# Kernel optimization log

Hardware: AMD Instinct MI355X
Metric: run time of the kernel (lower is better)

The kernel has to match this reference:

```python
import functools
import jax, jax.numpy as jnp
from jax import lax

D_MODEL = 2048
BATCH = 2
SEQ = 4096
DEPTH = 1
DEC_BATCH = 8
DEC_SEQ = 16
PAST_LEN = 1024

CHUNK = 64
HEAD_DIM = 64
RWKV_WIDTH = D_MODEL // 2
FOX_WIDTH = D_MODEL - RWKV_WIDTH
RWKV_HEADS = RWKV_WIDTH // HEAD_DIM
FOX_HEADS = FOX_WIDTH // HEAD_DIM
DECAY_LORA = 64
AAA_LORA = 64
GATE_LORA = 160
RWKV_PROJ = 3 * RWKV_WIDTH + DECAY_LORA + AAA_LORA + GATE_LORA
FOX_PROJ = 3 * FOX_WIDTH + FOX_HEADS + FOX_WIDTH
P_TOTAL = RWKV_PROJ + FOX_PROJ
D_FF = 4 * D_MODEL
Q_BLOCK = 128
ALPHA = (2 * DEPTH) ** 0.25
BETA = (8 * DEPTH) ** -0.25
LN_EPS = 1e-5
GN_EPS = 64e-5
RMS_EPS = 1e-6
ATTN_SCALE = HEAD_DIM ** -0.5


def layer_norm(x, g, b):
    xf = x.astype(jnp.float32)
    mu = jnp.mean(xf, -1, keepdims=True)
    var = jnp.mean(jnp.square(xf - mu), -1, keepdims=True)
    return ((xf - mu) * lax.rsqrt(var + LN_EPS) * g + b).astype(x.dtype)


def token_shift(p, prev, mu):
    p_prev = jnp.concatenate([prev.astype(p.dtype), p[:, :-1]], axis=1)
    return p + (p_prev - p) * mu


def rwkv7_mixer(ps, s0, w0, w2, a0, a2, g2, k_k, k_a, r_k, lnx_g, lnx_b):
    B, T, _ = ps.shape
    f32 = jnp.float32
    o1, o2, o3 = RWKV_WIDTH, 2 * RWKV_WIDTH, 3 * RWKV_WIDTH
    o4 = o3 + DECAY_LORA
    o5 = o4 + AAA_LORA
    r, k, v = ps[..., :o1], ps[..., o1:o2], ps[..., o2:o3]
    xw, xa, xg = ps[..., o3:o4], ps[..., o4:o5], ps[..., o5:]
    hs = (B, T, RWKV_HEADS, HEAD_DIM)
    wlog = -jax.nn.softplus(-(w0 + jnp.tanh(xw) @ w2).astype(f32)) - 0.5
    decay = jnp.exp(-jnp.exp(wlog)).reshape(hs)
    a_lr = jax.nn.sigmoid((a0 + xa @ a2).astype(f32))
    g = jax.nn.sigmoid(xg) @ g2
    kk = (k * k_k).astype(f32).reshape(hs)
    kk = kk / jnp.maximum(jnp.sqrt(jnp.sum(kk * kk, -1, keepdims=True)), 1e-12)
    k_h = (k.astype(f32) * (1.0 + (a_lr - 1.0) * k_a)).reshape(hs)
    a_h = a_lr.reshape(hs)
    r_h = r.astype(f32).reshape(hs)
    v_h = v.astype(f32).reshape(hs)

    def step(S, inp):
        r_t, w_t, k_t, v_t, a_t, b_t = inp
        sa = jnp.einsum('bhvk,bhk->bhv', S, a_t)
        S = S * w_t[:, :, None, :] + sa[..., None] * b_t[:, :, None, :] + v_t[..., None] * k_t[:, :, None, :]
        return S, jnp.einsum('bhvk,bhk->bhv', S, r_t)

    seqs = tuple(jnp.moveaxis(z, 1, 0) for z in (r_h, decay, k_h, v_h, -kk, kk * a_h))
    s_final, y = lax.scan(step, s0.astype(f32), seqs)
    y = jnp.moveaxis(y, 0, 1)
    mu = jnp.mean(y, -1, keepdims=True)
    var = jnp.mean(jnp.square(y - mu), -1, keepdims=True)
    yn = ((y - mu) * lax.rsqrt(var + GN_EPS)).reshape(B, T, RWKV_WIDTH) * lnx_g + lnx_b
    bonus = jnp.sum(r_h * k_h * r_k, -1, keepdims=True) * v_h
    out = (yn + bonus.reshape(B, T, RWKV_WIDTH)) * g
    return out.astype(ps.dtype), s_final


def fox_prompt_attention(q, k, v, logf):
    B, T, H, Dh = q.shape
    nb = T // Q_BLOCK
    f32 = jnp.float32
    c = jnp.cumsum(logf, axis=1)
    cT = jnp.moveaxis(c, -1, 1)
    kf = k.astype(f32)
    vf = v.astype(f32)
    qb = (q.astype(f32) * ATTN_SCALE).reshape(B, nb, Q_BLOCK, H, Dh).transpose(1, 0, 2, 3, 4)
    cb = c.reshape(B, nb, Q_BLOCK, H).transpose(1, 0, 3, 2)
    kpos = jnp.arange(T)

    def block(args):
        i, q_i, c_i = args
        qpos = i * Q_BLOCK + jnp.arange(Q_BLOCK)
        s = jnp.einsum('bqhd,bkhd->bhqk', q_i, kf) + (c_i[..., :, None] - cT[..., None, :])
        s = jnp.where(kpos[None, :] <= qpos[:, None], s, -jnp.inf)
        p = jax.nn.softmax(s, axis=-1)
        return jnp.einsum('bhqk,bkhd->bqhd', p, vf)

    o = lax.map(block, (jnp.arange(nb), qb, cb))
    return o.transpose(1, 0, 2, 3, 4).reshape(B, T, H, Dh)


def fox_sample_attention(q, k, v, logf, cache_k, cache_v, cache_logf):
    B, T, H, Dh = q.shape
    P = cache_k.shape[1]
    f32 = jnp.float32
    k_all = jnp.concatenate([cache_k.astype(f32), k.astype(f32)], axis=1)
    v_all = jnp.concatenate([cache_v.astype(f32), v.astype(f32)], axis=1)
    c = jnp.cumsum(jnp.concatenate([cache_logf.astype(f32), logf], axis=1), axis=1)
    cT = jnp.moveaxis(c, -1, 1)
    s = jnp.einsum('bqhd,bkhd->bhqk', q.astype(f32) * ATTN_SCALE, k_all) + (cT[..., P:, None] - cT[..., None, :])
    qpos = P + jnp.arange(T)
    kpos = jnp.arange(P + T)
    s = jnp.where(kpos[None, :] <= qpos[:, None], s, -jnp.inf)
    p = jax.nn.softmax(s, axis=-1)
    return jnp.einsum('bhqk,bkhd->bqhd', p, v_all)


def hybrid_layer(x, shift_prev, s0, fox_attn, w_in, rwkv_mu, rwkv_w0, rwkv_w2, rwkv_a0, rwkv_a2, rwkv_g2,
                 rwkv_k_k, rwkv_k_a, rwkv_r_k, rwkv_lnx_g, rwkv_lnx_b, fox_b_f, fox_out_g, w_o,
                 ln1_g, ln1_b, w_up, w_down, ln2_g, ln2_b):
    B, T, _ = x.shape
    f32 = jnp.float32
    proj = x @ w_in
    p_rwkv = proj[..., :RWKV_PROJ]
    p_fox = proj[..., RWKV_PROJ:]
    ps = token_shift(p_rwkv, shift_prev, rwkv_mu)
    y_r, s_new = rwkv7_mixer(ps, s0, rwkv_w0, rwkv_w2, rwkv_a0, rwkv_a2, rwkv_g2,
                             rwkv_k_k, rwkv_k_a, rwkv_r_k, rwkv_lnx_g, rwkv_lnx_b)
    hs = (B, T, FOX_HEADS, HEAD_DIM)
    q = p_fox[..., :FOX_WIDTH].reshape(hs)
    k = p_fox[..., FOX_WIDTH:2 * FOX_WIDTH].reshape(hs)
    v = p_fox[..., 2 * FOX_WIDTH:3 * FOX_WIDTH].reshape(hs)
    f_logit = p_fox[..., 3 * FOX_WIDTH:3 * FOX_WIDTH + FOX_HEADS]
    og = p_fox[..., 3 * FOX_WIDTH + FOX_HEADS:]
    logf = jax.nn.log_sigmoid((f_logit + fox_b_f).astype(f32))
    o = fox_attn(q, k, v, logf)
    o = o * lax.rsqrt(jnp.mean(jnp.square(o), -1, keepdims=True) + RMS_EPS)
    y_f = (o.reshape(B, T, FOX_WIDTH) * fox_out_g * jax.nn.sigmoid(og.astype(f32))).astype(x.dtype)
    mix = jnp.concatenate([y_r, y_f], axis=-1) @ w_o
    h = layer_norm(ALPHA * x + mix, ln1_g, ln1_b)
    ffn = jnp.square(jax.nn.relu(h @ w_up)) @ w_down
    out = layer_norm(ALPHA * h + ffn, ln2_g, ln2_b)
    return out, k, v, logf, s_new, p_rwkv[:, -1:]


def setup_inputs(seed: int = 0) -> dict:
    key = jax.random.key(seed)
    ks = iter(jax.random.split(key, 40))
    f32 = jnp.float32

    def nrm(shape, scale):
        return scale * jax.random.normal(next(ks), shape, f32)

    w0_base = jnp.tile(jnp.linspace(-6.0, -1.0, HEAD_DIM, dtype=f32), RWKV_HEADS)
    return {
        'x_prompt': nrm((BATCH, SEQ, D_MODEL), 1.0),
        'x_sample': nrm((DEC_BATCH, DEC_SEQ, D_MODEL), 1.0),
        'cache_fox_k': nrm((DEPTH, DEC_BATCH, PAST_LEN, FOX_HEADS, HEAD_DIM), 1.0),
        'cache_fox_v': nrm((DEPTH, DEC_BATCH, PAST_LEN, FOX_HEADS, HEAD_DIM), 1.0),
        'cache_fox_logf': jax.nn.log_sigmoid(3.0 + nrm((DEPTH, DEC_BATCH, PAST_LEN, FOX_HEADS), 0.5)),
        'state_rwkv_wkv': nrm((DEPTH, DEC_BATCH, RWKV_HEADS, HEAD_DIM, HEAD_DIM), 0.3),
        'state_rwkv_shift': nrm((DEPTH, DEC_BATCH, 1, RWKV_PROJ), 1.0),
        'w_in': nrm((DEPTH, D_MODEL, P_TOTAL), D_MODEL ** -0.5),
        'rwkv_mu': jax.random.uniform(next(ks), (DEPTH, RWKV_PROJ), f32),
        'rwkv_w0': w0_base + nrm((DEPTH, RWKV_WIDTH), 0.1),
        'rwkv_w2': nrm((DEPTH, DECAY_LORA, RWKV_WIDTH), 0.1 * DECAY_LORA ** -0.5),
        'rwkv_a0': nrm((DEPTH, RWKV_WIDTH), 0.1),
        'rwkv_a2': nrm((DEPTH, AAA_LORA, RWKV_WIDTH), 0.5 * AAA_LORA ** -0.5),
        'rwkv_g2': nrm((DEPTH, GATE_LORA, RWKV_WIDTH), GATE_LORA ** -0.5),
        'rwkv_k_k': 0.85 + nrm((DEPTH, RWKV_WIDTH), 0.02),
        'rwkv_k_a': 1.0 + nrm((DEPTH, RWKV_WIDTH), 0.02),
        'rwkv_r_k': -0.04 + nrm((DEPTH, RWKV_HEADS, HEAD_DIM), 0.01),
        'rwkv_lnx_g': 1.0 + nrm((DEPTH, RWKV_WIDTH), 0.02),
        'rwkv_lnx_b': nrm((DEPTH, RWKV_WIDTH), 0.02),
        'fox_b_f': 3.0 + nrm((DEPTH, FOX_HEADS), 0.5),
        'fox_out_g': 1.0 + nrm((DEPTH, FOX_WIDTH), 0.02),
        'w_o': nrm((DEPTH, D_MODEL, D_MODEL), BETA * D_MODEL ** -0.5),
        'ln1_g': 1.0 + nrm((DEPTH, D_MODEL), 0.02),
        'ln1_b': nrm((DEPTH, D_MODEL), 0.02),
        'w_up': nrm((DEPTH, D_MODEL, D_FF), D_MODEL ** -0.5),
        'w_down': nrm((DEPTH, D_FF, D_MODEL), BETA * D_FF ** -0.5),
        'ln2_g': 1.0 + nrm((DEPTH, D_MODEL), 0.02),
        'ln2_b': nrm((DEPTH, D_MODEL), 0.02),
    }


def reference(x_prompt, x_sample, cache_fox_k, cache_fox_v, cache_fox_logf, state_rwkv_wkv, state_rwkv_shift,
              w_in, rwkv_mu, rwkv_w0, rwkv_w2, rwkv_a0, rwkv_a2, rwkv_g2, rwkv_k_k, rwkv_k_a, rwkv_r_k,
              rwkv_lnx_g, rwkv_lnx_b, fox_b_f, fox_out_g, w_o, ln1_g, ln1_b, w_up, w_down, ln2_g, ln2_b):
    assert x_sample.shape[1] <= CHUNK
    xp, xs = x_prompt, x_sample
    bp = xp.shape[0]
    pk, pv, pf, pS, psh = [], [], [], [], []
    sk, sv, sf, sS, ssh = [], [], [], [], []
    for l in range(DEPTH):
        lw = (w_in[l], rwkv_mu[l], rwkv_w0[l], rwkv_w2[l], rwkv_a0[l], rwkv_a2[l], rwkv_g2[l],
              rwkv_k_k[l], rwkv_k_a[l], rwkv_r_k[l], rwkv_lnx_g[l], rwkv_lnx_b[l], fox_b_f[l], fox_out_g[l],
              w_o[l], ln1_g[l], ln1_b[l], w_up[l], w_down[l], ln2_g[l], ln2_b[l])
        shift0 = jnp.zeros((bp, 1, RWKV_PROJ), xp.dtype)
        s_zero = jnp.zeros((bp, RWKV_HEADS, HEAD_DIM, HEAD_DIM), jnp.float32)
        xp, k_p, v_p, f_p, S_p, sh_p = hybrid_layer(xp, shift0, s_zero, fox_prompt_attention, *lw)
        fox_s = functools.partial(fox_sample_attention, cache_k=cache_fox_k[l], cache_v=cache_fox_v[l],
                                  cache_logf=cache_fox_logf[l])
        xs, k_s, v_s, f_s, S_s, sh_s = hybrid_layer(xs, state_rwkv_shift[l], state_rwkv_wkv[l], fox_s, *lw)
        pk.append(k_p); pv.append(v_p); pf.append(f_p); pS.append(S_p); psh.append(sh_p)
        sk.append(k_s); sv.append(v_s); sf.append(f_s); sS.append(S_s); ssh.append(sh_s)
    return (xp, xs,
            jnp.stack(pk), jnp.stack(pv), jnp.stack(pf), jnp.stack(pS), jnp.stack(psh),
            jnp.stack(sk), jnp.stack(sv), jnp.stack(sf), jnp.stack(sS), jnp.stack(ssh))
```

## Files before the change

### kernel.hip

```cpp
#include <hip/hip_runtime.h>
#include <hip/hip_cooperative_groups.h>
#include <cstdio>
#include <cstdint>
namespace pg8 {
#define PG8_LAS __attribute__((address_space(3)))
typedef unsigned short bf16_t;
typedef short bf16x8 __attribute__((ext_vector_type(8)));
typedef float f32x4 __attribute__((ext_vector_type(4)));
typedef unsigned u32x4 __attribute__((ext_vector_type(4)));
constexpr int BM = 256, BK = 64, HALF = 128, HTB = HALF * BK * 2  , STAGE_BYTES = 8 * HTB, NXCD = 8, WGM = 8;

__host__ __device__ __forceinline__ int lds_byte(int r, int c) { const int st = (r >> 4) * 2 + (c >> 5), rr = r & 15, cc = c & 31, ob = rr * 64 + cc * 2; return st * 1024 + (ob ^ (((ob >> 9) & 1) << 5)); }
__host__ __device__ __forceinline__ void stage_rc(int b, int& R, int& C) { const int st = b / 1024, sb = b % 1024, swz = sb ^ (((sb >> 9) & 1) << 5); R = (st >> 1) * 16 + swz / 64; C = (st & 1) * 32 + (swz % 64) / 2; }
__host__ __device__ __forceinline__ int perm32(int rho) { const int n = rho >> 4, i = rho & 15; return 8 * (i >> 2) + 4 * n + (i & 3); }

struct Unit { int pm, pn, k0, nt, smp; };
struct Gemm { const bf16_t* A; const bf16_t* Bt; int M, N, K; };

struct StaticOrder {
    int nM, nN, nwg, G, c, ntk;
    __host__ __device__ void init(int M, int N, int K, int G_, int c_) { nM = M / BM; nN = N / BM; nwg = nM * nN; G = G_; c = c_; ntk = K / BK; }
    __host__ __device__ bool next(int i, Unit& u) const {
        const long L = (long)i * G + c; if (L >= nwg) return false;
        int wgid = (int)L; { const int q = nwg / NXCD, r = nwg % NXCD, xcd = wgid % NXCD, off = wgid / NXCD; wgid = (xcd < r ? xcd * (q + 1) : r * (q + 1) + (xcd - r) * q) + off; }
// ... 229 lines not shown
    __device__ __forceinline__ void operator()(const f32x4 (&acc)[2][2][4][2], const Unit& u, int wr, int wc, int fr, int fq) const {
        const int row0 = u.pm * BM + wr * 64 + fr;
        const int cb = u.pn * BM + wc * 32 + 8 * fq;
        rows<0>(acc, row0, cb); rows<1>(acc, row0, cb); rows<2>(acc, row0, cb); rows<3>(acc, row0, cb);
        rows<4>(acc, row0, cb); rows<5>(acc, row0, cb); rows<6>(acc, row0, cb); rows<7>(acc, row0, cb);
    }
};

struct EpiLora {
    static constexpr bool PERM = true, AFTER_DRAIN = false;
    float* W; bf16_t *ALR, *G; const float *w0, *a0;
    template <int REG> __device__ __forceinline__ void one(const f32x4 x0, const f32x4 x1, const int row, const int c0) const {
        if (REG == 0) {
            const f32x4 v0 = x0 + *(const f32x4*)(w0 + c0), v1 = x1 + *(const f32x4*)(w0 + c0 + 4);
            f32x4 r0, r1;
#pragma unroll
            for (int j = 0; j < 4; ++j) {
                const float p0 = v0[j], p1 = v1[j];
                const float l0 = fminf(p0, 0.f) - __logf(1.0f + __expf(-fabsf(p0))) - 0.5f, l1 = fminf(p1, 0.f) - __logf(1.0f + __expf(-fabsf(p1))) - 0.5f;
                r0[j] = __expf(-__expf(l0)); r1[j] = __expf(-__expf(l1));
            }
            float* o = W + (size_t)row * 1024 + c0; *(f32x4*)o = r0; *(f32x4*)(o + 4) = r1;
        } else if (REG == 1) {
            const f32x4 v0 = x0 + *(const f32x4*)(a0 + c0 - 1024), v1 = x1 + *(const f32x4*)(a0 + c0 - 1020);
            f32x4 a, b;
#pragma unroll
            for (int j = 0; j < 4; ++j) { a[j] = sigmoidf_(v0[j]); b[j] = sigmoidf_(v1[j]); }
            u32x4 w; w.x = cvt_pk_bf16(a[0], a[1]); w.y = cvt_pk_bf16(a[2], a[3]); w.z = cvt_pk_bf16(b[0], b[1]); w.w = cvt_pk_bf16(b[2], b[3]);
            *(u32x4*)(ALR + (size_t)row * 1024 + (c0 - 1024)) = w;
        } else {
            u32x4 w; w.x = cvt_pk_bf16(x0[0], x0[1]); w.y = cvt_pk_bf16(x0[2], x0[3]); w.z = cvt_pk_bf16(x1[0], x1[1]); w.w = cvt_pk_bf16(x1[2], x1[3]);
            *(u32x4*)(G + (size_t)row * 1024 + (c0 - 2048)) = w;
        }
    }
    template <int I, int REG> __device__ __forceinline__ void rows(const f32x4 (&acc)[2][2][4][2], const int row0, const int cb) const {
        constexpr int ai = I >> 2, m = I & 3;
        const int row = row0 + ai * HALF + m * 16;
        if (row < MR) { one<REG>(acc[ai][0][m][0], acc[ai][0][m][1], row, cb); one<REG>(acc[ai][1][m][0], acc[ai][1][m][1], row, cb + HALF); }
    }
    template <int REG> __device__ __forceinline__ void all(const f32x4 (&acc)[2][2][4][2], const int row0, const int cb) const {
        rows<0, REG>(acc, row0, cb); rows<1, REG>(acc, row0, cb); rows<2, REG>(acc, row0, cb); rows<3, REG>(acc, row0, cb);
        rows<4, REG>(acc, row0, cb); rows<5, REG>(acc, row0, cb); rows<6, REG>(acc, row0, cb); rows<7, REG>(acc, row0, cb);
    }
    __device__ __forceinline__ void operator()(const f32x4 (&acc)[2][2][4][2], const Unit& u, int wr, int wc, int fr, int fq) const {
        const int row0 = u.pm * BM + wr * 64 + fr;
        const int cb = u.pn * BM + wc * 32 + 8 * fq;
        const int reg = __builtin_amdgcn_readfirstlane(u.pn >> 2);
        if (reg == 0) all<0>(acc, row0, cb); else if (reg == 1) all<1>(acc, row0, cb); else all<2>(acc, row0, cb);
    }
};

struct EpiRes {
    static constexpr bool PERM = true, AFTER_DRAIN = false;
    const float* basep; float* Z; float* slab; int KC;
    __device__ __forceinline__ void operator()(const f32x4 (&acc)[2][2][4][2], const Unit& u, int wr, int wc, int fr, int fq) const {
        if (u.smp) {
            float* sp = slab + (size_t)(u.k0 / KC) * (128 * DM) + (size_t)(wr * 64 + fr) * DM + u.pn * BM + wc * 32 + 8 * fq;
#pragma unroll
            for (int m = 0; m < 4; ++m)
#pragma unroll
                for (int bj = 0; bj < 2; ++bj) { *(f32x4*)(sp + (size_t)m * 16 * DM + bj * HALF) = acc[0][bj][m][0]; *(f32x4*)(sp + (size_t)m * 16 * DM + bj * HALF + 4) = acc[0][bj][m][1]; }
            return;
        }
        const int row0 = u.pm * BM + wr * 64 + fr;
#pragma unroll
        for (int ai = 0; ai < 2; ++ai)
#pragma unroll
            for (int m = 0; m < 4; ++m) {
                const int row = row0 + ai * HALF + m * 16;
                const float* bp = basep + (size_t)row * DM;
                float* zp = Z + (size_t)row * DM;
#pragma unroll
                for (int bj = 0; bj < 2; ++bj) {
                    const int c0 = u.pn * BM + bj * HALF + wc * 32 + 8 * fq;
                    const f32x4 x0 = *(const f32x4*)(bp + c0), x1 = *(const f32x4*)(bp + c0 + 4);
                    *(f32x4*)(zp + c0) = x0 * ALPHA_RES + acc[ai][bj][m][0]; *(f32x4*)(zp + c0 + 4) = x1 * ALPHA_RES + acc[ai][bj][m][1];
                }
            }
    }
};

struct EpiUp {
    static constexpr bool PERM = true, AFTER_DRAIN = false;
    bf16_t* U;
    __device__ __forceinline__ void operator()(const f32x4 (&acc)[2][2][4][2], const Unit& u, int wr, int wc, int fr, int fq) const {
        const int row0 = u.pm * BM + wr * 64 + fr;
#pragma unroll
        for (int ai = 0; ai < 2; ++ai)
#pragma unroll
            for (int m = 0; m < 4; ++m) {
                bf16_t* rowp = U + (size_t)(row0 + ai * HALF + m * 16) * DFF + u.pn * BM + wc * 32 + 8 * fq;
#pragma unroll
                for (int bj = 0; bj < 2; ++bj) {
                    f32x4 v0 = acc[ai][bj][m][0], v1 = acc[ai][bj][m][1];
#pragma unroll
                    for (int j = 0; j < 4; ++j) { const float a = fmaxf(v0[j], 0.f), b = fmaxf(v1[j], 0.f); v0[j] = a * a; v1[j] = b * b; }
                    u32x4 w; w.x = cvt_pk_bf16(v0[0], v0[1]); w.y = cvt_pk_bf16(v0[2], v0[3]); w.z = cvt_pk_bf16(v1[0], v1[1]); w.w = cvt_pk_bf16(v1[2], v1[3]);
                    *(u32x4*)(rowp + bj * HALF) = w;
                }
            }
    }
};

__device__ __forceinline__ float wave_sum(float v) {
#pragma unroll
    for (int o = 1; o < 64; o <<= 1) v += __shfl_xor(v, o);
    return v;
}
__device__ __forceinline__ float wave_max(float v) {
#pragma unroll
    for (int o = 1; o < 64; o <<= 1) v = fmaxf(v, __shfl_xor(v, o));
    return v;
}
__device__ __forceinline__ float red32(float v) {
#pragma unroll
    for (int o = 1; o < 32; o <<= 1) v += __shfl_xor(v, o);
    return v;
}
template <int CTRL> __device__ __forceinline__ float dpp_add(float x) {
    return x + __builtin_bit_cast(float, __builtin_amdgcn_update_dpp(0, __builtin_bit_cast(int, x), CTRL, 0xf, 0xf, false));
}
__device__ __forceinline__ float row16_sum(float x) {
    x = dpp_add<0xB1>(x); x = dpp_add<0x4E>(x); x = dpp_add<0x141>(x); x = dpp_add<0x140>(x); return x;
}

__device__ __forceinline__ void p0_transpose_item(const float* __restrict__ W, int K, int N, bf16_t* __restrict__ WT, LAS float* scr, int item, int lane) {
    const int nblk = (N + 31) >> 5, kb = item / nblk, nb = item - kb * nblk, k0 = 64 * kb, n0 = 32 * nb;
    const int kr = lane >> 3, n4 = (lane & 7) * 4; const bool ok = (n0 + n4) < N;
// ... 94 lines not shown
    }
    const int gw = blockIdx.x * 8 + wave;
    if (gw < 32) {
        const int b = gw >> 4, h = gw & 15, t0 = lane * 64;
        const float* lf = a.out + OFF_PLOGF + ((size_t)b * TP + t0) * 16 + h;
        float loc = 0.f;
        for (int i = 0; i < 64; ++i) loc += lf[i * 16];
        float inc = loc;
#pragma unroll
        for (int o = 1; o < 64; o <<= 1) { const float n = __shfl_up(inc, o); if (lane >= o) inc += n; }
        float run = inc - loc;
        bf16_t* KE = (bf16_t*)(ws + WS_KE) + ((size_t)gw * TP + t0) * 4;
        for (int i = 0; i < 64; ++i) {
            run += lf[i * 16];
            const float kb = -run * LOG2E;
            const unsigned hi = f2bf(kb); const float r1 = kb - bf2f(hi);
            const unsigned mid = f2bf(r1); const float r2 = r1 - bf2f(mid);
            const unsigned lo = f2bf(r2);
            u32x2 o; o.x = hi | (mid << 16); o.y = lo;
            *(u32x2*)(KE + i * 4) = o;
        }
    }
}

__device__ __forceinline__ void ln_phase(float* Z, const float* g, const float* bta, bf16_t* HB, const float* sbase, const float* slab, const int nslab) {
    const int tid = threadIdx.x, lane = tid & 63, wave = tid >> 6;
    const int gw = blockIdx.x * 8 + wave, NGW = gridDim.x * 8;
    for (int it = gw; it < MT; it += NGW) {
        const int row = (it < 128) ? MP + it : (it < MR ? it - 128 : it);
        if (row >= MR) { if (HB) { u32x4* o = (u32x4*)(HB + (size_t)row * DM); for (int j = 0; j < 4; ++j) o[64 * j + lane] = (u32x4){0u, 0u, 0u, 0u}; } continue; }
        f32x4* zr = (f32x4*)(Z + (size_t)row * DM);
        f32x4 v[8]; float s = 0.f;
        if (row < MP) {
#pragma unroll
            for (int j = 0; j < 8; ++j) v[j] = zr[64 * j + lane];
        } else {
            const f32x4* br = (const f32x4*)(sbase + (size_t)(row - MP) * DM);
#pragma unroll
            for (int j = 0; j < 8; ++j) v[j] = br[64 * j + lane] * ALPHA_RES;
            for (int k = 0; k < nslab; ++k) { const f32x4* sr = (const f32x4*)(slab + ((size_t)k * 128 + (row - MP)) * DM);
#pragma unroll
                for (int j = 0; j < 8; ++j) v[j] += sr[64 * j + lane]; }
        }
#pragma unroll
        for (int j = 0; j < 8; ++j) s += (v[j][0] + v[j][1]) + (v[j][2] + v[j][3]);
        const float mean = wave_sum(s) * (1.f / DM); float s2 = 0.f;
#pragma unroll
        for (int j = 0; j < 8; ++j) { v[j] = v[j] - mean; s2 += (v[j][0] * v[j][0] + v[j][1] * v[j][1]) + (v[j][2] * v[j][2] + v[j][3] * v[j][3]); }
        const float rstd = rsqrtf(wave_sum(s2) * (1.f / DM) + 1e-5f);
#pragma unroll
        for (int j = 0; j < 8; ++j) {
            const f32x4 gg = ((const f32x4*)g)[64 * j + lane], bb = ((const f32x4*)bta)[64 * j + lane];
            const f32x4 y = v[j] * rstd * gg + bb;
            zr[64 * j + lane] = y;
            if (HB) { u32x2 o; o.x = pk2(y[0], y[1]); o.y = pk2(y[2], y[3]); *(u32x2*)(HB + (size_t)row * DM + (64 * j + lane) * 4) = o; }
        }
    }
}

__device__ __forceinline__ float row32_sum(float x) {
    x = row16_sum(x);
    float xa = x, xb = x;
    asm volatile("s_nop 1\n\tv_permlane32_swap_b32 %0, %1" : "+v"(xa), "+v"(xb));
    return xa + xb;
}
__device__ __forceinline__ float half32_sum(float x) {
    x = row16_sum(x);
    return x + __shfl_xor(x, 16);
}
template <bool SAMPLE>
__device__ __forceinline__ void scan_unit(const Args& a, unsigned char* lds, int b, int h, int qt, int sbi) {
    constexpr int TC = SAMPLE ? 16 : 32, NCH = SAMPLE ? 1 : (TP / 32), NS = TC / 8;
    const int tid = threadIdx.x, lane = tid & 63, w = __builtin_amdgcn_readfirstlane(tid >> 6);
    const size_t rowbase = SAMPLE ? (size_t)(MP + b * 16) : (size_t)b * TP;
    unsigned char* ws = a.ws;
    float* buf = (float*)lds;
    if (w < 4) {
        const int s = lane & 15, row = qt * 16 + w * 4 + (lane >> 4);
        bf16_t* YM = (bf16_t*)(ws + WS_YMIX) + rowbase * DM + h * 64 + row;
        typedef float f32x2 __attribute__((ext_vector_type(2)));
        f32x2 S01 = (f32x2){0.f, 0.f}, S23 = (f32x2){0.f, 0.f};
        if (SAMPLE) { const f32x4 x = *(const f32x4*)(a.in[5] + ((size_t)(b * 16 + h) * 64 + row) * 64 + 4 * s); S01 = x.lo; S23 = x.hi; }
        __syncthreads();
        for (int n = 0; n < NCH; ++n) {
            const float* bb = buf + (n & 1) * (TC * 384);
#pragma unroll 1
            for (int hf = 0; hf < TC / 16; ++hf) {
                float yk = 0.f;
#pragma unroll 8
                for (int st = 0; st < 16; ++st) {
                    const float* p = bb + (hf * 16 + st) * 384;
                    const f32x4 w4 = *(const f32x4*)(p + 4 * s), kh4 = *(const f32x4*)(p + 64 + 4 * s), a4 = *(const f32x4*)(p + 128 + 4 * s), b4 = *(const f32x4*)(p + 192 + 4 * s), r4 = *(const f32x4*)(p + 256 + 4 * s);
                    const float v = p[320 + row];
                    const f32x2 vv = (f32x2){v, v};
                    const f32x2 pv = S01 * a4.lo + S23 * a4.hi;
                    const f32x2 u01 = S01 * w4.lo + vv * kh4.lo, u23 = S23 * w4.hi + vv * kh4.hi;
                    const float sa = row16_sum(pv.x + pv.y);
                    const f32x2 sv = (f32x2){sa, sa};
                    S01 = sv * b4.lo + u01; S23 = sv * b4.hi + u23;
                    const f32x2 qv = S01 * r4.lo + S23 * r4.hi;
                    const float y = row16_sum(qv.x + qv.y);
                    yk = (s == st) ? y : yk;
                }
                YM[((size_t)n * TC + hf * 16 + s) * DM] = (bf16_t)f2bf(yk);
            }
            __syncthreads();
        }
        *(f32x4*)(a.out + (SAMPLE ? OFF_SWKV : OFF_PWKV) + ((size_t)(b * 16 + h) * 64 + row) * 64 + 4 * s) = (f32x4){S01.x, S01.y, S23.x, S23.y};
    } else {
        const bf16_t* PR = (const bf16_t*)(ws + WS_PR); const float* Wd = (const float*)(ws + WS_W); const bf16_t* ALR = (const bf16_t*)(ws + WS_ALR);
        const int ptid = tid - 256, pst = ptid >> 5, cp = ptid & 31, ch = h * 64 + 2 * cp;
        const float mur0 = a.in[8][ch], mur1 = a.in[8][ch + 1], muk0 = a.in[8][1024 + ch], muk1 = a.in[8][1025 + ch], muv0 = a.in[8][2048 + ch], muv1 = a.in[8][2049 + ch];
        const float kk0 = a.in[14][ch], kk1 = a.in[14][ch + 1], ka0 = a.in[15][ch], ka1 = a.in[15][ch + 1];
        unsigned rc[NS], kc[NS], vc[NS], rp[NS], kp[NS], vp[NS], al[NS]; float w0[NS], w1[NS];
#define SCAN_LOAD(n) do { _Pragma("unroll") for (int i_ = 0; i_ < NS; ++i_) { const int st_ = pst + 8 * i_; const size_t row_ = rowbase + (size_t)(n) * TC + st_; const bf16_t* pr_ = PR + row_ * RPROJ + ch; \
        rc[i_] = *(const unsigned*)pr_; kc[i_] = *(const unsigned*)(pr_ + 1024); vc[i_] = *(const unsigned*)(pr_ + 2048); \
        if ((n) > 0 || st_ > 0) { rp[i_] = *(const unsigned*)(pr_ - RPROJ); kp[i_] = *(const unsigned*)(pr_ - RPROJ + 1024); vp[i_] = *(const unsigned*)(pr_ - RPROJ + 2048); } else { rp[i_] = 0u; kp[i_] = 0u; vp[i_] = 0u; } \
        { const float* wp_ = Wd + row_ * 1024 + ch; w0[i_] = wp_[0]; w1[i_] = wp_[1]; } al[i_] = *(const unsigned*)(ALR + row_ * 1024 + ch); } } while (0)
#define SCAN_PREP(n) do { _Pragma("unroll") for (int i_ = 0; i_ < NS; ++i_) { const int st_ = pst + 8 * i_; float* bb_ = buf + ((n) & 1) * (TC * 384) + st_ * 384; \
        const float r0_ = bflo(rc[i_]), r1_ = bfhi(rc[i_]), k0_ = bflo(kc[i_]), k1_ = bfhi(kc[i_]), v0_ = bflo(vc[i_]), v1_ = bfhi(vc[i_]); \
        float rq0 = bflo(rp[i_]), rq1 = bfhi(rp[i_]), kq0 = bflo(kp[i_]), kq1 = bfhi(kp[i_]), vq0 = bflo(vp[i_]), vq1 = bfhi(vp[i_]); \
        if (SAMPLE && (n) == 0 && st_ == 0) { const float* sh_ = a.in[6] + (size_t)b * RPROJ + ch; rq0 = sh_[0]; rq1 = sh_[1]; kq0 = sh_[1024]; kq1 = sh_[1025]; vq0 = sh_[2048]; vq1 = sh_[2049]; } \
        const float rs0 = r0_ + (rq0 - r0_) * mur0, rs1 = r1_ + (rq1 - r1_) * mur1, ks0 = k0_ + (kq0 - k0_) * muk0, ks1 = k1_ + (kq1 - k1_) * muk1; \
        const float vs0 = v0_ + (vq0 - v0_) * muv0, vs1 = v1_ + (vq1 - v1_) * muv1; \
        const float n0_ = ks0 * kk0, n1_ = ks1 * kk1; const float ss_ = half32_sum(n0_ * n0_ + n1_ * n1_); const float inv_ = 1.0f / fmaxf(sqrtf(ss_), 1e-12f); \
        const float kn0 = n0_ * inv_, kn1 = n1_ * inv_, al0 = bflo(al[i_]), al1 = bfhi(al[i_]); \
        const float kh0 = ks0 * (1.0f + (al0 - 1.0f) * ka0), kh1 = ks1 * (1.0f + (al1 - 1.0f) * ka1); \
        *(float2*)(bb_ + 2 * cp) = make_float2(w0[i_], w1[i_]); *(float2*)(bb_ + 64 + 2 * cp) = make_float2(kh0, kh1); *(float2*)(bb_ + 128 + 2 * cp) = make_float2(-kn0, -kn1); \
        *(float2*)(bb_ + 192 + 2 * cp) = make_float2(kn0 * al0, kn1 * al1); *(float2*)(bb_ + 256 + 2 * cp) = make_float2(rs0, rs1); *(float2*)(bb_ + 320 + 2 * cp) = make_float2(vs0, vs1); } } while (0)
        SCAN_LOAD(0); SCAN_PREP(0);
        if (NCH > 1) SCAN_LOAD(1);
        LAS float* tscr = (LAS float*)((LAS unsigned char*)lds + 98304 + (w - 4) * 8448);
        f32x4 tv[8]; int tit = -1; const int pw = sbi * 4 + (w - 4);
        __syncthreads();
        for (int n = 0; n < NCH; ++n) {
            if (!SAMPLE && tit >= 0) late_item_finish(a, tit, lane, tv, tscr);
            if (n + 1 < NCH) { SCAN_PREP(n + 1); if (n + 2 < NCH) SCAN_LOAD(n + 2); }
            if (!SAMPLE) { tit = pw + 512 * n; if (tit < I_O + I_UP + I_DN) late_item_load(a, tit, lane, tv); else tit = -1; }
            __syncthreads();
        }
        if (!SAMPLE && tit >= 0) late_item_finish(a, tit, lane, tv, tscr);
#undef SCAN_LOAD
#undef SCAN_PREP
    }
}

__device__ __forceinline__ void phase_gn(const Args& a) {
    const int tid = threadIdx.x, lane = tid & 63, wave = tid >> 6;
    const int gw = blockIdx.x * 8 + wave, NGW = gridDim.x * 8;
    unsigned char* ws = a.ws;
    const bf16_t* PR = (const bf16_t*)(ws + WS_PR); const bf16_t* ALR = (const bf16_t*)(ws + WS_ALR); const bf16_t* Gt = (const bf16_t*)(ws + WS_G); bf16_t* YM = (bf16_t*)(ws + WS_YMIX);
    const float* mu = a.in[8];
    for (int item = gw; item < MR * 16; item += NGW) {
        const int row = item >> 4, h = item & 15, ch = h * 64 + lane;
        const int t = (row < MP) ? (row & (TP - 1)) : ((row - MP) & 15);
        const float y = bf2f(YM[(size_t)row * DM + ch]);
        const bf16_t* pr = PR + (size_t)row * RPROJ + ch;
        const float r = bf2f(pr[0]), k = bf2f(pr[1024]), v = bf2f(pr[2048]);
        float rq = 0.f, kq = 0.f, vq = 0.f;
        if (t > 0) { rq = bf2f(pr[-RPROJ]); kq = bf2f(pr[1024 - RPROJ]); vq = bf2f(pr[2048 - RPROJ]); }
        else if (row >= MP) { const float* sh = a.in[6] + (size_t)((row - MP) >> 4) * RPROJ + ch; rq = sh[0]; kq = sh[1024]; vq = sh[2048]; }
        const float rs = r + (rq - r) * mu[ch], ks = k + (kq - k) * mu[1024 + ch], vs = v + (vq - v) * mu[2048 + ch];
        const float alr = bf2f(ALR[(size_t)row * 1024 + ch]);
        const float kh = ks * (1.0f + (alr - 1.0f) * a.in[15][ch]);
        const float bo = wave_sum(rs * kh * a.in[16][ch]);
        const float mean = wave_sum(y) * (1.f / 64.f); const float d = y - mean;
        const float var = wave_sum(d * d) * (1.f / 64.f); const float rstd = rsqrtf(var + 64e-5f);
        const float o = (d * rstd * a.in[17][ch] + a.in[18][ch] + bo * vs) * bf2f(Gt[(size_t)row * 1024 + ch]);
        YM[(size_t)row * DM + ch] = (bf16_t)f2bf(o);
    }
}

__device__ __forceinline__ int crow(int r, int hi) { return (r & 3) + 8 * (r >> 2) + 4 * hi; }
__device__ __forceinline__ void attn_unit(const Args& a, unsigned char* lds, int bh, int qb) {
    const int tid = threadIdx.x, lane = tid & 63, w = tid >> 6, r32 = lane & 31, hi = lane >> 5;
    const int b = bh >> 4, h = bh & 15;
    unsigned char* ws = a.ws;
    const bf16_t* Q = (const bf16_t*)(ws + WS_Q); const bf16_t* KB = (const bf16_t*)(ws + WS_KB); const bf16_t* VT = (const bf16_t*)(ws + WS_VT);
    const bf16_t* KE = (const bf16_t*)(ws + WS_KE); const bf16_t* OG = (const bf16_t*)(ws + WS_OG); bf16_t* YM = (bf16_t*)(ws + WS_YMIX);
    bf16_t* Kt = (bf16_t*)lds;
    bf16_t* Vt = (bf16_t*)(lds + 18432);
    bf16_t* Et = (bf16_t*)(lds + 18432 + 17408);
    const size_t tokbase = (size_t)b * TP;
    const int q0 = qb * 256 + w * 32;
    bf16x8 qf[4];
    { const bf16_t* qp = Q + (tokbase + q0 + r32) * 1024 + h * 64 + hi * 8;
#pragma unroll
      for (int s = 0; s < 4; ++s) qf[s] = *(const bf16x8*)(qp + 16 * s); }
    bf16x8 qx = (bf16x8){0, 0, 0, 0, 0, 0, 0, 0};
    if (hi == 0) { qx[0] = (short)0x3F80; qx[1] = (short)0x3F80; qx[2] = (short)0x3F80; }
    f32x16 ot0, ot1;
#pragma unroll
    for (int r = 0; r < 16; ++r) { ot0[r] = 0.f; ot1[r] = 0.f; }
    float mrun = -INFINITY, lrun = 0.f;
    const int NT = 4 * (qb + 1);
    const int srow = tid >> 3, sch = tid & 7;
    const bf16_t* kg = KB + (tokbase + srow) * 1024 + h * 64 + sch * 8;
    const bf16_t* vg = VT + ((size_t)bh * 64 + srow) * TP + sch * 8;
    const bf16_t* eg = KE + ((size_t)bh * TP + (tid & 63)) * 4;
    u32x4 kreg, vreg; u32x2 ereg = (u32x2){0u, 0u};
#define ATT_LOAD(t) do { kreg = *(const u32x4*)(kg + (size_t)(t) * 64 * 1024); vreg = *(const u32x4*)(vg + (t) * 64); if (tid < 64) ereg = *(const u32x2*)(eg + (t) * 64 * 4); } while (0)
#define ATT_WRITE(bufi) do { *(u32x4*)(Kt + (bufi) * 4608 + srow * 72 + sch * 8) = kreg; \
        *(u32x2*)(Vt + (bufi) * 4352 + srow * 68 + sch * 8) = (u32x2){vreg.x, vreg.y}; *(u32x2*)(Vt + (bufi) * 4352 + srow * 68 + sch * 8 + 4) = (u32x2){vreg.z, vreg.w}; \
        if (tid < 64) *(u32x2*)(Et + (bufi) * 256 + tid * 4) = ereg; } while (0)
    ATT_LOAD(0); ATT_WRITE(0);
    __syncthreads();
    for (int t = 0; t < NT; ++t) {
        const int cur = t & 1;
        if (t + 1 < NT) ATT_LOAD(t + 1);
        if (64 * t <= q0 + 31) {
            const bf16_t* kb_ = Kt + cur * 4608; const bf16_t* vb_ = Vt + cur * 4352; const bf16_t* eb_ = Et + cur * 256;
            f32x16 st0, st1;
#pragma unroll
            for (int r = 0; r < 16; ++r) { st0[r] = 0.f; st1[r] = 0.f; }
#pragma unroll
            for (int s = 0; s < 4; ++s) {
                const bf16x8 k0 = *(const bf16x8*)(kb_ + r32 * 72 + 16 * s + 8 * hi), k1 = *(const bf16x8*)(kb_ + (32 + r32) * 72 + 16 * s + 8 * hi);
                st0 = __builtin_amdgcn_mfma_f32_32x32x16_bf16(k0, qf[s], st0, 0, 0, 0);
                st1 = __builtin_amdgcn_mfma_f32_32x32x16_bf16(k1, qf[s], st1, 0, 0, 0);
            }
            {
// ... 122 lines not shown
    for (int qq = 0; qq < 2; ++qq) {
        float* sr = sc + (2 * w + qq) * 1040;
        float mx = -INFINITY;
        for (int j = lane; j < 1040; j += 64) mx = fmaxf(mx, sr[j]);
        mx = wave_max(mx);
        float sum = 0.f;
        for (int j = lane; j < 1040; j += 64) { const float p = __builtin_amdgcn_exp2f(sr[j] - mx); sr[j] = p; sum += p; }
        sum = wave_sum(sum);
        const float inv = 1.0f / sum;
        for (int j = lane; j < 1040; j += 64) sr[j] *= inv;
    }
    __syncthreads();
    {
        float acc[16];
#pragma unroll
        for (int q = 0; q < 16; ++q) acc[q] = 0.f;
        const float* vbase = cv + (((size_t)b * 1024) * 16 + h) * 64 + lane;
#pragma unroll 16
        for (int j = w; j < 1024; j += 8) {
            const float vv = vbase[(size_t)j * 1024];
#pragma unroll
            for (int q = 0; q < 16; ++q) acc[q] = fmaf(sc[q * 1040 + j], vv, acc[q]);
        }
        for (int j = 1024 + w; j < 1040; j += 8) {
            const float vv = a.out[OFF_SV + ((size_t)(b * 16 + j - 1024) * 16 + h) * 64 + lane];
#pragma unroll
            for (int q = 0; q < 16; ++q) acc[q] = fmaf(sc[q * 1040 + j], vv, acc[q]);
        }
#pragma unroll
        for (int q = 0; q < 16; ++q) red[(w * 16 + q) * 64 + lane] = acc[q];
    }
    __syncthreads();
    for (int pass = 0; pass < 2; ++pass) {
        const int q = w + 8 * pass;
        float o = 0.f;
#pragma unroll
        for (int ww = 0; ww < 8; ++ww) o += red[(ww * 16 + q) * 64 + lane];
        const float ss = wave_sum(o * o);
        const float rinv = rsqrtf(ss * (1.f / 64.f) + 1e-6f);
        const size_t row = (size_t)(MP + b * 16 + q); const int col = h * 64 + lane;
        const float y = o * rinv * a.in[20][col] * bf2f(OG[row * 1024 + col]);
        YM[row * DM + 1024 + col] = (bf16_t)f2bf(y);
    }
    __syncthreads();
}

__device__ __forceinline__ int next_work(unsigned* ctr, unsigned char* lds) {
    volatile unsigned* wordp = (volatile unsigned*)(lds + LDS_WORD_OFF);
    if (threadIdx.x == 0) *wordp = __hip_atomic_fetch_add(ctr, 1u, __ATOMIC_RELAXED, __HIP_MEMORY_SCOPE_AGENT);
    __syncthreads();
    const int v = (int)*wordp;
    __syncthreads();
    return v;
}

__device__ __forceinline__ void sample_up_small(const Args& a) {
    const int tid = threadIdx.x, lane = tid & 63, w = tid >> 6, fr = lane & 15, fq = lane >> 4;
    unsigned char* ws = a.ws;
    const bf16_t* HBr = (const bf16_t*)(ws + WS_HB) + (size_t)(MP + 16 * w + fr) * DM + 8 * fq;
    bf16_t* U = (bf16_t*)(ws + WS_U);
    for (int cb = blockIdx.x; cb < DFF / 32; cb += gridDim.x) {
        const bf16_t* B0 = (const bf16_t*)(ws + WS_WUP) + (size_t)(32 * cb + fr) * DM + 8 * fq;
        const bf16_t* B1 = B0 + (size_t)16 * DM;
        f32x4 acc0 = (f32x4){0.f, 0.f, 0.f, 0.f}, acc1 = acc0;
#pragma unroll 8
        for (int kk = 0; kk < DM / 32; ++kk) {
            const bf16x8 av = *(const bf16x8*)(HBr + 32 * kk), b0 = *(const bf16x8*)(B0 + 32 * kk), b1 = *(const bf16x8*)(B1 + 32 * kk);
            acc0 = __builtin_amdgcn_mfma_f32_16x16x32_bf16(av, b0, acc0, 0, 0, 0);
            acc1 = __builtin_amdgcn_mfma_f32_16x16x32_bf16(av, b1, acc1, 0, 0, 0);
        }
#pragma unroll
        for (int r = 0; r < 4; ++r) {
            bf16_t* o = U + (size_t)(MP + 16 * w + 4 * fq + r) * DFF + 32 * cb + fr;
            const float x0 = fmaxf(acc0[r], 0.f), x1 = fmaxf(acc1[r], 0.f);
            o[0] = (bf16_t)f2bf(x0 * x0); o[16] = (bf16_t)f2bf(x1 * x1);
        }
    }
}

#define GAS __attribute__((address_space(1)))
#define RLX_AGENT __ATOMIC_RELAXED, __HIP_MEMORY_SCOPE_AGENT
#define XB_TMO      128
#define XB_XCNT(j)  (256  + 64 * (j))
#define XB_XSUB(j)  (1280 + 64 * (j))
#define XB_XGEN(j)  (2304 + 64 * (j))
#define XB_TOP      3328
#define XB_TOPGEN   3392
#define XCD_BAR_WORDS 3456
#define XB_SPIN_CAP (1u << 18)

__device__ __forceinline__ unsigned xb_ld(unsigned* p)              { return __hip_atomic_load(p, __ATOMIC_RELAXED, __HIP_MEMORY_SCOPE_AGENT); }
__device__ __forceinline__ unsigned xb_add(unsigned* p, unsigned v) { return __hip_atomic_fetch_add(p, v, __ATOMIC_RELAXED, __HIP_MEMORY_SCOPE_AGENT); }
__device__ __forceinline__ unsigned xb_xcc_id() { return (unsigned)__builtin_amdgcn_s_getreg((3 << 11) | 20) & 0xFu; }
#define XB_SPIN(cond, bar) do { unsigned _sp = 0; while (cond) { __builtin_amdgcn_s_sleep(1); \
    if ((++_sp & 255u) == 0u) { if (xb_ld(&(bar)[XB_TMO])) break; if (_sp > XB_SPIN_CAP) { atomicAdd(&(bar)[XB_TMO], 1u); break; } } } } while (0)

struct XcdBarrier {
    unsigned* bar; unsigned x;
    volatile LAS unsigned* st;
};

__device__ __forceinline__ XcdBarrier xcd_barrier_post(unsigned* bar, volatile LAS unsigned* st) {
    XcdBarrier b; b.bar = bar; b.x = xb_xcc_id(); b.st = st;
    if (threadIdx.x == 0) (void)xb_add(&bar[XB_XCNT(b.x)], 1u);
    return b;
}
__device__ __forceinline__ void xcd_barrier_complete(unsigned* bar, unsigned x, unsigned& nloc, unsigned& nx) {
    const unsigned G = gridDim.x * gridDim.y * gridDim.z;
    unsigned sum, cnt, mine, sp = 0u;
    for (;;) {
        sum = 0u; cnt = 0u; mine = 0u;
#pragma unroll
        for (unsigned j = 0; j < 16; ++j) { const unsigned c = xb_ld(&bar[XB_XCNT(j)]); sum += c; cnt += (c > 0u) ? 1u : 0u; mine = (j == x) ? c : mine; }
        if (sum == G) break;
        __builtin_amdgcn_s_sleep(1);
        if ((++sp & 255u) == 0u) { if (xb_ld(&bar[XB_TMO])) break; if (sp > XB_SPIN_CAP) { atomicAdd(&bar[XB_TMO], 1u); break; } }
    }
    nloc = mine > 0u ? mine : 1u; nx = cnt > 0u ? cnt : 1u;
}

__device__ __forceinline__ void xcd_barrier(const XcdBarrier& b) {
    asm volatile("s_waitcnt vmcnt(0)" ::: "memory");
    __syncthreads();
    if (threadIdx.x == 0) {
        unsigned* bar = b.bar;
        __builtin_amdgcn_s_waitcnt(0);
        unsigned nloc = b.st[0], nx = b.st[1];
        if (nloc == 0u) { xcd_barrier_complete(bar, b.x, nloc, nx); b.st[0] = nloc; b.st[1] = nx; }
        const unsigned old = xb_add(&bar[XB_XSUB(b.x)], 1u);
        const unsigned gen = old / nloc;
// ... 9 lines not shown
            asm volatile("s_waitcnt vmcnt(0)" ::: "memory");
        } else {
            XB_SPIN(xb_ld(&bar[XB_XGEN(b.x)]) == gen, bar);
            __builtin_amdgcn_fence(__ATOMIC_ACQUIRE, "agent");
            asm volatile("s_waitcnt vmcnt(0)" ::: "memory");
        }
    }
    __syncthreads();
}

__global__ void __launch_bounds__(512, 2) mk_fwd(Args a) {
    extern __shared__ __attribute__((aligned(16))) unsigned char lds[];
    LAS unsigned char* ldsl = (LAS unsigned char*)lds;
    const int lo = a.ph_lo, hi = a.ph_hi, G = gridDim.x;
    unsigned char* ws = a.ws;
#ifndef PH_MASK
#define PH_MASK 0x7ff
#endif
#define IN(k) (((PH_MASK >> (k)) & 1) && lo <= (k) && (k) < hi)
    if (threadIdx.x < 4) ((LAS unsigned*)(ldsl + LDS_BARW_OFF))[threadIdx.x] = 0u;
    __syncthreads();
    XcdBarrier bar = xcd_barrier_post((unsigned*)(ws + WS_CTL) + CW_BAR, (volatile LAS unsigned*)(ldsl + LDS_BARW_OFF));
    if (a.ph_hi > 1000) cg::this_grid().sync();
#define SEAM(k) do { if (IN(k) && IN((k) + 1)) xcd_barrier(bar); } while (0)
    if (IN(0)) { phase0(a, ldsl); }
    SEAM(0);
    if (IN(1)) {
        Gemm g{(const bf16_t*)(ws + WS_XB), (const bf16_t*)(ws + WS_WIN), MT, NIN, DM}; StaticOrder S; S.init(MT, NIN, DM, G, (int)blockIdx.x);
        EpiIn E{(bf16_t*)(ws + WS_PR), (bf16_t*)(ws + WS_Q), (bf16_t*)(ws + WS_KB), (bf16_t*)(ws + WS_VT), (bf16_t*)(ws + WS_OG), a.out, a.in[19]};
        gemm_phase<EpiIn, StaticOrder, true, true>(ldsl, g, S, E);
    }
    SEAM(1);
    if (IN(2)) { phase2(a); }
    SEAM(2);
    if (IN(3)) {
        Gemm g{(const bf16_t*)(ws + WS_LIN), (const bf16_t*)(ws + WS_LORA), MT, NL, KL}; StaticOrder S; S.init(MT, NL, KL, G, (int)blockIdx.x);
        EpiLora E{(float*)(ws + WS_W), (bf16_t*)(ws + WS_ALR), (bf16_t*)(ws + WS_G), a.in[9], a.in[11]};
        gemm_phase<EpiLora, StaticOrder, true, true>(ldsl, g, S, E);
    }
    SEAM(3);
    if (IN(4)) {
        unsigned* ctr = (unsigned*)(ws + WS_CTL) + 128 * a.rep;
        const int pm_ = a.pad ? a.pad : 7;
        if (blockIdx.x < 128) { if (pm_ & 1) { const int sb = (int)blockIdx.x; const int bh = (sb & 7) * 4 + ((sb >> 3) >> 2); scan_unit<false>(a, lds, bh >> 4, bh & 15, (sb >> 3) & 3, sb); } }
        else if (pm_ & 2) { for (;;) { const int i = next_work(ctr, lds); if (i >= 512) break; attn_unit(a, lds, i & 31, 15 - (i >> 5)); } }
        if (pm_ & 4) for (;;) { const int j = next_work(ctr + 64, lds); if (j >= 640) break;
            if (j < 128) sattn_unit(a, lds, j); else { const int u = j - 128; scan_unit<true>(a, lds, u >> 6, (u >> 2) & 15, u & 3, 0); } }
    }
    SEAM(4);
    if (IN(5)) { phase_gn(a); }
    SEAM(5);
    if (IN(6)) {
        Gemm g{(const bf16_t*)(ws + WS_YMIX), (const bf16_t*)(ws + WS_WO), MT, DM, DM}; SplitOrder S; S.init(DM, DM, G, (int)blockIdx.x, 512);
        EpiRes E{a.in[0], a.out, (float*)(ws + WS_SLAB1), 512};
        gemm_phase<EpiRes, SplitOrder, true, true>(ldsl, g, S, E);
    }
    SEAM(6);
    if (IN(7)) { ln_phase(a.out, a.in[22], a.in[23], (bf16_t*)(ws + WS_HB), a.in[1], (const float*)(ws + WS_SLAB1), 4); }
    SEAM(7);
    if (IN(8)) {
        sample_up_small(a);
        Gemm g{(const bf16_t*)(ws + WS_HB), (const bf16_t*)(ws + WS_WUP), MP, DFF, DM}; StaticOrder S; S.init(MP, DFF, DM, G, (int)blockIdx.x);
        EpiUp E{(bf16_t*)(ws + WS_U)};
        gemm_phase<EpiUp, StaticOrder, true, true>(ldsl, g, S, E);
    }
    SEAM(8);
    if (IN(9)) {
        Gemm g{(const bf16_t*)(ws + WS_U), (const bf16_t*)(ws + WS_WDN), MT, DM, DFF}; SplitOrder S; S.init(DM, DFF, G, (int)blockIdx.x, 1024);
        EpiRes E{a.out, a.out, (float*)(ws + WS_SLAB2), 1024};
        gemm_phase<EpiRes, SplitOrder, true, true>(ldsl, g, S, E);
    }
    SEAM(9);
    if (IN(10)) { ln_phase(a.out, a.in[26], a.in[27], nullptr, a.out + OFF_YS, (const float*)(ws + WS_SLAB2), 8); }
#undef IN
#undef SEAM
}
}

extern "C" void kernel_launch(void* const* d_in, const int* in_sizes, int n_in, void* d_out, int out_size, void* d_ws, size_t ws_size, hipStream_t stream) {
    using namespace pg8;
    static int grid = 0;
    if (grid == 0) {
        if (n_in != 28 || (size_t)out_size != OUT_TOTAL || ws_size < WS_END) { fprintf(stderr, "kernel_launch: unexpected problem (n_in %d, out %d, ws %zu); nothing launched\n", n_in, out_size, ws_size); grid = -1; return; }
        int dev = 0, cus = 0, per_cu = 0;
        if (hipGetDevice(&dev) != hipSuccess || hipDeviceGetAttribute(&cus, hipDeviceAttributeMultiprocessorCount, dev) != hipSuccess) { grid = -1; return; }
        if (hipFuncSetAttribute((const void*)mk_fwd, hipFuncAttributeMaxDynamicSharedMemorySize, LDS_BYTES) != hipSuccess) { fprintf(stderr, "kernel_launch: hipFuncSetAttribute failed\n"); grid = -1; return; }
        if (hipOccupancyMaxActiveBlocksPerMultiprocessor(&per_cu, (const void*)mk_fwd, 512, LDS_BYTES) != hipSuccess || per_cu < 1) { fprintf(stderr, "kernel_launch: occupancy query says %d\n", per_cu); per_cu = 1; }
        (void)hipGetLastError();
        grid = cus;
    }
    if (grid < 0) return;
    if (hipMemsetAsync((char*)d_ws + WS_CTL, 0, 65536, stream) != hipSuccess) { fprintf(stderr, "kernel_launch: hipMemsetAsync failed\n"); return; }
    Args a{};
    for (int i = 0; i < 28; ++i) a.in[i] = (const float*)d_in[i];
    a.out = (float*)d_out; a.ws = (unsigned char*)d_ws;
#if ONE_LAUNCH
    a.ph_lo = 0; a.ph_hi = NPH;
    void* args[] = {&a};
    hipError_t e = hipLaunchCooperativeKernel((const void*)mk_fwd, dim3(grid), dim3(512), args, LDS_BYTES, stream);
    if (e != hipSuccess) fprintf(stderr, "kernel_launch: cooperative launch failed: %s (grid %d)\n", hipGetErrorString(e), grid);
#else
#ifndef PROBE_DUP
#define PROBE_DUP -1
#endif
#ifndef PROBE_MODE
#define PROBE_MODE 0
#endif
    for (int p = 0; p < NPH; ++p) { a.ph_lo = p; a.ph_hi = p + 1; a.rep = 0; a.pad = 0; hipLaunchKernelGGL(mk_fwd, dim3(grid), dim3(512), LDS_BYTES, stream, a);
        if (p == PROBE_DUP) { a.rep = 1; a.pad = PROBE_MODE; hipLaunchKernelGGL(mk_fwd, dim3(grid), dim3(512), LDS_BYTES, stream, a); } }
#endif
}
```

Measured before the change: 1.542 ms.

## Precompute RWKV bonus in scan, use bf16 residual base, fold sample rows into up GEMM

The scan unit now computes the RWKV bonus term (r·k̂·r_k summed per head, times v) and writes it as bf16 into the output buffer as scratch, so the group-norm phase no longer reloads the projections and token-shift state. The first LayerNorm skips the fp32 store for prompt rows, and the down-projection residual reads the bf16 HB copy instead of fp32. The separate small sample up-projection is removed and the sample rows go through the main up GEMM (MT rows). This cuts memory traffic, but the residual base now comes from bf16-rounded values and the output buffer is reused as scratch.

```diff
diff --git a/kernel.hip b/kernel.hip
--- a/kernel.hip
+++ b/kernel.hip
@@ -305,7 +305,7 @@
 
 struct EpiRes {
     static constexpr bool PERM = true, AFTER_DRAIN = false;
-    const float* basep; float* Z; float* slab; int KC;
+    const float* basep; const bf16_t* baseh; float* Z; float* slab; int KC;
     __device__ __forceinline__ void operator()(const f32x4 (&acc)[2][2][4][2], const Unit& u, int wr, int wc, int fr, int fq) const {
         if (u.smp) {
             float* sp = slab + (size_t)(u.k0 / KC) * (128 * DM) + (size_t)(wr * 64 + fr) * DM + u.pn * BM + wc * 32 + 8 * fq;
@@ -326,7 +326,9 @@
 #pragma unroll
                 for (int bj = 0; bj < 2; ++bj) {
                     const int c0 = u.pn * BM + bj * HALF + wc * 32 + 8 * fq;
-                    const f32x4 x0 = *(const f32x4*)(bp + c0), x1 = *(const f32x4*)(bp + c0 + 4);
+                    f32x4 x0, x1;
+                    if (basep) { x0 = *(const f32x4*)(bp + c0); x1 = *(const f32x4*)(bp + c0 + 4); }
+                    else { const u32x4 hb = *(const u32x4*)(baseh + (size_t)row * DM + c0); x0 = (f32x4){bflo(hb.x), bfhi(hb.x), bflo(hb.y), bfhi(hb.y)}; x1 = (f32x4){bflo(hb.z), bfhi(hb.z), bflo(hb.w), bfhi(hb.w)}; }
                     *(f32x4*)(zp + c0) = x0 * ALPHA_RES + acc[ai][bj][m][0]; *(f32x4*)(zp + c0 + 4) = x1 * ALPHA_RES + acc[ai][bj][m][1];
                 }
             }
@@ -527,7 +529,7 @@
         for (int j = 0; j < 8; ++j) {
             const f32x4 gg = ((const f32x4*)g)[64 * j + lane], bb = ((const f32x4*)bta)[64 * j + lane];
             const f32x4 y = v[j] * rstd * gg + bb;
-            zr[64 * j + lane] = y;
+            if (!HB || row >= MP) zr[64 * j + lane] = y;
             if (HB) { u32x2 o; o.x = pk2(y[0], y[1]); o.y = pk2(y[2], y[3]); *(u32x2*)(HB + (size_t)row * DM + (64 * j + lane) * 4) = o; }
         }
     }
@@ -586,7 +588,8 @@
         const bf16_t* PR = (const bf16_t*)(ws + WS_PR); const float* Wd = (const float*)(ws + WS_W); const bf16_t* ALR = (const bf16_t*)(ws + WS_ALR);
         const int ptid = tid - 256, pst = ptid >> 5, cp = ptid & 31, ch = h * 64 + 2 * cp;
         const float mur0 = a.in[8][ch], mur1 = a.in[8][ch + 1], muk0 = a.in[8][1024 + ch], muk1 = a.in[8][1025 + ch], muv0 = a.in[8][2048 + ch], muv1 = a.in[8][2049 + ch];
-        const float kk0 = a.in[14][ch], kk1 = a.in[14][ch + 1], ka0 = a.in[15][ch], ka1 = a.in[15][ch + 1];
+        const float kk0 = a.in[14][ch], kk1 = a.in[14][ch + 1], ka0 = a.in[15][ch], ka1 = a.in[15][ch + 1], rk0 = a.in[16][ch], rk1 = a.in[16][ch + 1];
+        bf16_t* BV = (bf16_t*)a.out;
         unsigned rc[NS], kc[NS], vc[NS], rp[NS], kp[NS], vp[NS], al[NS]; float w0[NS], w1[NS];
 #define SCAN_LOAD(n) do { _Pragma("unroll") for (int i_ = 0; i_ < NS; ++i_) { const int st_ = pst + 8 * i_; const size_t row_ = rowbase + (size_t)(n) * TC + st_; const bf16_t* pr_ = PR + row_ * RPROJ + ch; \
         rc[i_] = *(const unsigned*)pr_; kc[i_] = *(const unsigned*)(pr_ + 1024); vc[i_] = *(const unsigned*)(pr_ + 2048); \
@@ -601,6 +604,7 @@
         const float n0_ = ks0 * kk0, n1_ = ks1 * kk1; const float ss_ = half32_sum(n0_ * n0_ + n1_ * n1_); const float inv_ = 1.0f / fmaxf(sqrtf(ss_), 1e-12f); \
         const float kn0 = n0_ * inv_, kn1 = n1_ * inv_, al0 = bflo(al[i_]), al1 = bfhi(al[i_]); \
         const float kh0 = ks0 * (1.0f + (al0 - 1.0f) * ka0), kh1 = ks1 * (1.0f + (al1 - 1.0f) * ka1); \
+        { const float bo_ = half32_sum(rs0 * kh0 * rk0 + rs1 * kh1 * rk1); if ((cp >> 3) == qt) *(unsigned*)(BV + (rowbase + (size_t)(n) * TC + st_) * 1024 + ch) = pk2(bo_ * vs0, bo_ * vs1); } \
         *(float2*)(bb_ + 2 * cp) = make_float2(w0[i_], w1[i_]); *(float2*)(bb_ + 64 + 2 * cp) = make_float2(kh0, kh1); *(float2*)(bb_ + 128 + 2 * cp) = make_float2(-kn0, -kn1); \
         *(float2*)(bb_ + 192 + 2 * cp) = make_float2(kn0 * al0, kn1 * al1); *(float2*)(bb_ + 256 + 2 * cp) = make_float2(rs0, rs1); *(float2*)(bb_ + 320 + 2 * cp) = make_float2(vs0, vs1); } } while (0)
         SCAN_LOAD(0); SCAN_PREP(0);
@@ -624,24 +628,14 @@
     const int tid = threadIdx.x, lane = tid & 63, wave = tid >> 6;
     const int gw = blockIdx.x * 8 + wave, NGW = gridDim.x * 8;
     unsigned char* ws = a.ws;
-    const bf16_t* PR = (const bf16_t*)(ws + WS_PR); const bf16_t* ALR = (const bf16_t*)(ws + WS_ALR); const bf16_t* Gt = (const bf16_t*)(ws + WS_G); bf16_t* YM = (bf16_t*)(ws + WS_YMIX);
-    const float* mu = a.in[8];
+    const bf16_t* Gt = (const bf16_t*)(ws + WS_G); bf16_t* YM = (bf16_t*)(ws + WS_YMIX); const bf16_t* BV = (const bf16_t*)a.out;
     for (int item = gw; item < MR * 16; item += NGW) {
         const int row = item >> 4, h = item & 15, ch = h * 64 + lane;
-        const int t = (row < MP) ? (row & (TP - 1)) : ((row - MP) & 15);
         const float y = bf2f(YM[(size_t)row * DM + ch]);
-        const bf16_t* pr = PR + (size_t)row * RPROJ + ch;
-        const float r = bf2f(pr[0]), k = bf2f(pr[1024]), v = bf2f(pr[2048]);
-        float rq = 0.f, kq = 0.f, vq = 0.f;
-        if (t > 0) { rq = bf2f(pr[-RPROJ]); kq = bf2f(pr[1024 - RPROJ]); vq = bf2f(pr[2048 - RPROJ]); }
-        else if (row >= MP) { const float* sh = a.in[6] + (size_t)((row - MP) >> 4) * RPROJ + ch; rq = sh[0]; kq = sh[1024]; vq = sh[2048]; }
-        const float rs = r + (rq - r) * mu[ch], ks = k + (kq - k) * mu[1024 + ch], vs = v + (vq - v) * mu[2048 + ch];
-        const float alr = bf2f(ALR[(size_t)row * 1024 + ch]);
-        const float kh = ks * (1.0f + (alr - 1.0f) * a.in[15][ch]);
-        const float bo = wave_sum(rs * kh * a.in[16][ch]);
+        const float bv = bf2f(BV[(size_t)row * 1024 + ch]), g = bf2f(Gt[(size_t)row * 1024 + ch]);
         const float mean = wave_sum(y) * (1.f / 64.f); const float d = y - mean;
         const float var = wave_sum(d * d) * (1.f / 64.f); const float rstd = rsqrtf(var + 64e-5f);
-        const float o = (d * rstd * a.in[17][ch] + a.in[18][ch] + bo * vs) * bf2f(Gt[(size_t)row * 1024 + ch]);
+        const float o = (d * rstd * a.in[17][ch] + a.in[18][ch] + bv) * g;
         YM[(size_t)row * DM + ch] = (bf16_t)f2bf(o);
     }
 }
@@ -870,30 +864,6 @@
     const int v = (int)*wordp;
     __syncthreads();
     return v;
-}
-
-__device__ __forceinline__ void sample_up_small(const Args& a) {
-    const int tid = threadIdx.x, lane = tid & 63, w = tid >> 6, fr = lane & 15, fq = lane >> 4;
-    unsigned char* ws = a.ws;
-    const bf16_t* HBr = (const bf16_t*)(ws + WS_HB) + (size_t)(MP + 16 * w + fr) * DM + 8 * fq;
-    bf16_t* U = (bf16_t*)(ws + WS_U);
-    for (int cb = blockIdx.x; cb < DFF / 32; cb += gridDim.x) {
-        const bf16_t* B0 = (const bf16_t*)(ws + WS_WUP) + (size_t)(32 * cb + fr) * DM + 8 * fq;
-        const bf16_t* B1 = B0 + (size_t)16 * DM;
-        f32x4 acc0 = (f32x4){0.f, 0.f, 0.f, 0.f}, acc1 = acc0;
-#pragma unroll 8
-        for (int kk = 0; kk < DM / 32; ++kk) {
-            const bf16x8 av = *(const bf16x8*)(HBr + 32 * kk), b0 = *(const bf16x8*)(B0 + 32 * kk), b1 = *(const bf16x8*)(B1 + 32 * kk);
-            acc0 = __builtin_amdgcn_mfma_f32_16x16x32_bf16(av, b0, acc0, 0, 0, 0);
-            acc1 = __builtin_amdgcn_mfma_f32_16x16x32_bf16(av, b1, acc1, 0, 0, 0);
-        }
-#pragma unroll
-        for (int r = 0; r < 4; ++r) {
-            bf16_t* o = U + (size_t)(MP + 16 * w + 4 * fq + r) * DFF + 32 * cb + fr;
-            const float x0 = fmaxf(acc0[r], 0.f), x1 = fmaxf(acc1[r], 0.f);
-            o[0] = (bf16_t)f2bf(x0 * x0); o[16] = (bf16_t)f2bf(x1 * x1);
-        }
-    }
 }
 
 #define GAS __attribute__((address_space(1)))
@@ -1009,22 +979,21 @@
     SEAM(5);
     if (IN(6)) {
         Gemm g{(const bf16_t*)(ws + WS_YMIX), (const bf16_t*)(ws + WS_WO), MT, DM, DM}; SplitOrder S; S.init(DM, DM, G, (int)blockIdx.x, 512);
-        EpiRes E{a.in[0], a.out, (float*)(ws + WS_SLAB1), 512};
+        EpiRes E{a.in[0], nullptr, a.out, (float*)(ws + WS_SLAB1), 512};
         gemm_phase<EpiRes, SplitOrder, true, true>(ldsl, g, S, E);
     }
     SEAM(6);
     if (IN(7)) { ln_phase(a.out, a.in[22], a.in[23], (bf16_t*)(ws + WS_HB), a.in[1], (const float*)(ws + WS_SLAB1), 4); }
     SEAM(7);
     if (IN(8)) {
-        sample_up_small(a);
-        Gemm g{(const bf16_t*)(ws + WS_HB), (const bf16_t*)(ws + WS_WUP), MP, DFF, DM}; StaticOrder S; S.init(MP, DFF, DM, G, (int)blockIdx.x);
+        Gemm g{(const bf16_t*)(ws + WS_HB), (const bf16_t*)(ws + WS_WUP), MT, DFF, DM}; StaticOrder S; S.init(MT, DFF, DM, G, (int)blockIdx.x);
         EpiUp E{(bf16_t*)(ws + WS_U)};
         gemm_phase<EpiUp, StaticOrder, true, true>(ldsl, g, S, E);
     }
     SEAM(8);
     if (IN(9)) {
         Gemm g{(const bf16_t*)(ws + WS_U), (const bf16_t*)(ws + WS_WDN), MT, DM, DFF}; SplitOrder S; S.init(DM, DFF, G, (int)blockIdx.x, 1024);
-        EpiRes E{a.out, a.out, (float*)(ws + WS_SLAB2), 1024};
+        EpiRes E{nullptr, (const bf16_t*)(ws + WS_HB), a.out, (float*)(ws + WS_SLAB2), 1024};
         gemm_phase<EpiRes, SplitOrder, true, true>(ldsl, g, S, E);
     }
     SEAM(9);
```

Result: no change. 1.534 ms (-0.5%).
